# Performance work log

Measured on AMD Instinct MI355X. Metric: run time of the kernel, lower is better.

The kernel has to match this reference:

```python
"""Hybrid decoder layer: parallel head groups (RG-LRU | Mamba-2 SSD) + PEER channel mixer.

Input  x: (BATCH, SEQ, D_MODEL) float32.
Output  : (BATCH, SEQ, D_MODEL) = final RMSNorm of the residual stream after DEPTH layers.
Each layer:
  h = RMSNorm(x); p = h @ W_in (one combined projection, columns partitioned among head groups)
  group A (RG-LRU, 16 heads): conv4 -> block-diagonal gates -> linear recurrence (lax.scan) * gelu(gate)
  group B (Mamba-2 SSD, 16 heads, 2 B/C groups): conv4 on x/B/C -> silu -> chunked SSD scan + D skip
                            -> RMSNorm(y * silu(z))
  x = x + concat(A, B) @ W_out
  x = x + PEER(RMSNorm(x))   (8 retrieval heads, product keys, 128^2 single-neuron experts)
"""
import math
import jax, jax.numpy as jnp
from jax import lax
import numpy as np

D_MODEL = 2048
BATCH = 8
SEQ = 2048
DEPTH = 1

D_MIX = D_MODEL
CONV_WIDTH = 4
LRU_WIDTH = D_MIX // 2
LRU_HEADS = 16
LRU_HEAD_DIM = LRU_WIDTH // LRU_HEADS
LRU_C = 8.0
SSD_WIDTH = D_MIX - LRU_WIDTH
SSD_HEAD_DIM = 64
SSD_HEADS = SSD_WIDTH // SSD_HEAD_DIM
SSD_GROUPS = 2
SSD_STATE = 128
SSD_CHUNK = 128
SSD_CONV_DIM = SSD_WIDTH + 2 * SSD_GROUPS * SSD_STATE
IN_SPLITS = (LRU_WIDTH, LRU_WIDTH, SSD_WIDTH, SSD_CONV_DIM, SSD_HEADS)
IN_PROJ_DIM = sum(IN_SPLITS)
PEER_HEADS = 8
PEER_N_KEYS = 128
PEER_N_EXPERTS = PEER_N_KEYS * PEER_N_KEYS
PEER_QUERY_DIM = 256
PEER_HALF = PEER_QUERY_DIM // 2
PEER_TOPK = 16
PEER_TOKEN_BLOCK = 128
EPS = 1e-6


def rmsnorm(x, w):
    xf = x.astype(jnp.float32)
    y = xf * lax.rsqrt(jnp.mean(xf * xf, axis=-1, keepdims=True) + EPS)
    return (y * w.astype(jnp.float32)).astype(x.dtype)


def causal_depthwise_conv(x, w, b):
    c = x.shape[-1]
    y = lax.conv_general_dilated(
        x, w[:, None, :].astype(x.dtype), window_strides=(1,),
        padding=[(CONV_WIDTH - 1, 0)], dimension_numbers=('NWC', 'WIO', 'NWC'),
        feature_group_count=c)
    return y + b.astype(x.dtype)


def rglru(xb, wa, ba, wx, bx, lam):
    bsz, s, w = xb.shape
    xh = xb.reshape(bsz, s, LRU_HEADS, LRU_HEAD_DIM)
    r = jax.nn.sigmoid((jnp.einsum('bshi,hij->bshj', xh, wa).reshape(bsz, s, w) + ba).astype(jnp.float32))
    i = jax.nn.sigmoid((jnp.einsum('bshi,hij->bshj', xh, wx).reshape(bsz, s, w) + bx).astype(jnp.float32))
    log_a = -LRU_C * r * jax.nn.softplus(-lam.astype(jnp.float32))
    a = jnp.exp(log_a)
    b = jnp.sqrt(-jnp.expm1(2.0 * log_a)) * (i * xb.astype(jnp.float32))

    def step(h, ab):
        a_t, b_t = ab
        h = a_t * h + b_t
        return h, h

    _, hs = lax.scan(step, jnp.zeros((bsz, w), jnp.float32),
                     (a.transpose(1, 0, 2), b.transpose(1, 0, 2)))
    return hs.transpose(1, 0, 2).astype(xb.dtype)


def segsum(x):
    t = x.shape[-1]
    xx = jnp.broadcast_to(x[..., None], x.shape + (t,))
    xx = jnp.where(jnp.tril(jnp.ones((t, t), bool), -1), xx, 0.0)
    ss = jnp.cumsum(xx, axis=-2)
    return jnp.where(jnp.tril(jnp.ones((t, t), bool), 0), ss, -jnp.inf)


def ssd_chunked(x, dt, a, bm, cm):
    bsz, s, h, p = x.shape
    nc = s // SSD_CHUNK
    rep = h // SSD_GROUPS
    bh = jnp.repeat(bm, rep, axis=2).reshape(bsz, nc, SSD_CHUNK, h, SSD_STATE)
    ch = jnp.repeat(cm, rep, axis=2).reshape(bsz, nc, SSD_CHUNK, h, SSD_STATE)
    xc = (x * dt[..., None]).reshape(bsz, nc, SSD_CHUNK, h, p)
    adt = (a * dt).reshape(bsz, nc, SSD_CHUNK, h).transpose(0, 3, 1, 2)
    a_cs = jnp.cumsum(adt, axis=-1)
    lmat = jnp.exp(segsum(adt))
    scores = jnp.einsum('bclhn,bcshn->bhcls', ch, bh) * lmat
    y_diag = jnp.einsum('bhcls,bcshp->bclhp', scores, xc)
    decay_states = jnp.exp(a_cs[..., -1:] - a_cs)
    states = jnp.einsum('bclhn,bhcl,bclhp->bchpn', bh, decay_states, xc)
    states = jnp.concatenate([jnp.zeros_like(states[:, :1]), states], axis=1)
    chunk_decay = jnp.exp(segsum(jnp.pad(a_cs[..., -1], ((0, 0), (0, 0), (1, 0)))))
    states = jnp.einsum('bhzc,bchpn->bzhpn', chunk_decay, states)[:, :-1]
    y_off = jnp.einsum('bclhn,bchpn,bhcl->bclhp', ch, states, jnp.exp(a_cs))
    return (y_diag + y_off).reshape(bsz, s, h, p)


def peer(h, wq, sub_keys, u, v):
    bsz, s, d = h.shape
    q = (h @ wq).astype(jnp.float32).reshape(bsz, s, PEER_HEADS, 2, PEER_HALF)
    sc = jnp.einsum('bshkd,hknd->bshkn', q, sub_keys.astype(jnp.float32))
    s1, i1 = lax.top_k(sc[..., 0, :], PEER_TOPK)
    s2, i2 = lax.top_k(sc[..., 1, :], PEER_TOPK)
    cand_s = (s1[..., :, None] + s2[..., None, :]).reshape(bsz, s, PEER_HEADS, PEER_TOPK * PEER_TOPK)
    cand_i = (i1[..., :, None] * PEER_N_KEYS + i2[..., None, :]).reshape(bsz, s, PEER_HEADS, PEER_TOPK * PEER_TOPK)
    top_s, top_pos = lax.top_k(cand_s, PEER_TOPK)
    idx = jnp.take_along_axis(cand_i, top_pos, axis=-1)
    g = jax.nn.softmax(top_s, axis=-1)
    n_blocks = (bsz * s) // PEER_TOKEN_BLOCK
    hb = h.reshape(n_blocks, PEER_TOKEN_BLOCK, d)
    ib = idx.reshape(n_blocks, PEER_TOKEN_BLOCK, PEER_HEADS * PEER_TOPK)
    gb = g.astype(h.dtype).reshape(n_blocks, PEER_TOKEN_BLOCK, PEER_HEADS * PEER_TOPK)

    def block(args):
        hx, ix, gx = args
        u_sel = jnp.take(u, ix, axis=0)
        act = jax.nn.gelu(jnp.einsum('tkd,td->tk', u_sel, hx))
        v_sel = jnp.take(v, ix, axis=0)
        return jnp.einsum('tk,tkd->td', gx * act, v_sel)

    out = lax.map(block, (hb, ib, gb))
    return out.reshape(bsz, s, d)


def setup_inputs(seed: int = 0) -> dict:
    key = jax.random.key(seed)
    ks = jax.random.split(key, 32)
    f32 = jnp.float32

    def nrm(k, shape, scale):
        return jax.random.normal(k, shape, f32) * scale

    def gain(k, shape):
        return 1.0 + 0.02 * jax.random.normal(k, shape, f32)

    a8 = jax.random.uniform(ks[10], (DEPTH, LRU_WIDTH), f32, 0.9, 0.999)
    sig = a8 ** (1.0 / LRU_C)
    lru_lambda = jnp.log(sig) - jnp.log1p(-sig)
    dt0 = jnp.exp(jax.random.uniform(ks[13], (DEPTH, SSD_HEADS), f32, math.log(1e-3), math.log(1e-1)))
    ssd_dt_bias = dt0 + jnp.log(-jnp.expm1(-dt0))
    ssd_a_log = jnp.log(jax.random.uniform(ks[14], (DEPTH, SSD_HEADS), f32, 1.0, 16.0))
    return {
        'x': nrm(ks[0], (BATCH, SEQ, D_MODEL), 1.0),
        'norm_mix_w': gain(ks[1], (DEPTH, D_MODEL)),
        'w_in': nrm(ks[2], (DEPTH, D_MODEL, IN_PROJ_DIM), D_MODEL ** -0.5),
        'lru_conv_w': nrm(ks[3], (DEPTH, CONV_WIDTH, LRU_WIDTH), CONV_WIDTH ** -0.5),
        'lru_conv_b': nrm(ks[4], (DEPTH, LRU_WIDTH), 0.02),
        'lru_wa': nrm(ks[5], (DEPTH, LRU_HEADS, LRU_HEAD_DIM, LRU_HEAD_DIM), LRU_HEAD_DIM ** -0.5),
        'lru_ba': nrm(ks[6], (DEPTH, LRU_WIDTH), 0.02),
        'lru_wx': nrm(ks[7], (DEPTH, LRU_HEADS, LRU_HEAD_DIM, LRU_HEAD_DIM), LRU_HEAD_DIM ** -0.5),
        'lru_bx': nrm(ks[8], (DEPTH, LRU_WIDTH), 0.02),
        'lru_lambda': lru_lambda,
        'ssd_conv_w': nrm(ks[11], (DEPTH, CONV_WIDTH, SSD_CONV_DIM), CONV_WIDTH ** -0.5),
        'ssd_conv_b': nrm(ks[12], (DEPTH, SSD_CONV_DIM), 0.02),
        'ssd_dt_bias': ssd_dt_bias,
        'ssd_a_log': ssd_a_log,
        'ssd_d': gain(ks[15], (DEPTH, SSD_HEADS)),
        'ssd_norm_w': gain(ks[16], (DEPTH, SSD_WIDTH)),
        'w_out': nrm(ks[17], (DEPTH, D_MIX, D_MODEL), D_MIX ** -0.5),
        'norm_ffn_w': gain(ks[18], (DEPTH, D_MODEL)),
        'peer_wq': nrm(ks[19], (DEPTH, D_MODEL, PEER_HEADS * PEER_QUERY_DIM), D_MODEL ** -0.5),
        'peer_sub_keys': nrm(ks[20], (DEPTH, PEER_HEADS, 2, PEER_N_KEYS, PEER_HALF), PEER_HALF ** -0.5),
        'peer_u': nrm(ks[21], (DEPTH, PEER_N_EXPERTS, D_MODEL), D_MODEL ** -0.5),
        'peer_v': nrm(ks[22], (DEPTH, PEER_N_EXPERTS, D_MODEL), 0.1),
        'norm_final_w': gain(ks[23], (D_MODEL,)),
    }


def reference(x, norm_mix_w, w_in, lru_conv_w, lru_conv_b, lru_wa, lru_ba, lru_wx, lru_bx,
              lru_lambda, ssd_conv_w, ssd_conv_b, ssd_dt_bias, ssd_a_log, ssd_d, ssd_norm_w,
              w_out, norm_ffn_w, peer_wq, peer_sub_keys, peer_u, peer_v, norm_final_w):
    bsz, s, _ = x.shape
    split_at = [int(v) for v in np.cumsum(IN_SPLITS)[:-1]]
    for l in range(DEPTH):
        h = rmsnorm(x, norm_mix_w[l])
        proj = h @ w_in[l]
        lru_x, lru_gate, ssd_z, ssd_xbc, ssd_dt = jnp.split(proj, split_at, axis=-1)
        xl = causal_depthwise_conv(lru_x, lru_conv_w[l], lru_conv_b[l])
        y_lru = rglru(xl, lru_wa[l], lru_ba[l], lru_wx[l], lru_bx[l], lru_lambda[l]) * jax.nn.gelu(lru_gate)
        xbc = jax.nn.silu(causal_depthwise_conv(ssd_xbc, ssd_conv_w[l], ssd_conv_b[l]))
        xs, bm, cm = jnp.split(xbc, [SSD_WIDTH, SSD_WIDTH + SSD_GROUPS * SSD_STATE], axis=-1)
        xs_h = xs.astype(jnp.float32).reshape(bsz, s, SSD_HEADS, SSD_HEAD_DIM)
        dt = jax.nn.softplus(ssd_dt.astype(jnp.float32) + ssd_dt_bias[l].astype(jnp.float32))
        a = -jnp.exp(ssd_a_log[l].astype(jnp.float32))
        y = ssd_chunked(xs_h, dt, a,
                        bm.astype(jnp.float32).reshape(bsz, s, SSD_GROUPS, SSD_STATE),
                        cm.astype(jnp.float32).reshape(bsz, s, SSD_GROUPS, SSD_STATE))
        y = y + ssd_d[l].astype(jnp.float32)[:, None] * xs_h
        y = y.reshape(bsz, s, SSD_WIDTH).astype(x.dtype)
        y_ssd = rmsnorm(y * jax.nn.silu(ssd_z), ssd_norm_w[l])
        x = x + jnp.concatenate([y_lru, y_ssd], axis=-1) @ w_out[l]
        h = rmsnorm(x, norm_ffn_w[l])
        x = x + peer(h, peer_wq[l], peer_sub_keys[l], peer_u[l], peer_v[l])
    return rmsnorm(x, norm_final_w)
```

## Files before the change

### kernel.hip

```cpp
#include <hip/hip_runtime.h>
#include <hip/hip_cooperative_groups.h>
#include <cstdio>
namespace cg = cooperative_groups;

#ifndef DBL_PHASE
#define DBL_PHASE -1
#endif
#ifndef SINGLE_LAUNCH
#define SINGLE_LAUNCH 1
#endif

typedef unsigned short bf16_t;
typedef short bf16x8 __attribute__((ext_vector_type(8)));
typedef float f32x4 __attribute__((ext_vector_type(4)));
typedef unsigned u32x4 __attribute__((ext_vector_type(4)));
typedef unsigned u32x2 __attribute__((ext_vector_type(2)));
typedef __bf16 bf2_t __attribute__((ext_vector_type(2)));

#define T_TOK 16384
#define DM 2048
#define LDP 4736
#define NPAD1 4864
#define NTHR 512
#define HTHR 256
#define SMEM_HALF 73728
#define SMEM_BYTES 147456
#define EPSV 1e-6f
#define MIB ((size_t)1 << 20)

#define OFF_XB (0 * MIB)
#define OFF_PROJ (64 * MIB)
#define OFF_X1B (64 * MIB)
#define OFF_Q (128 * MIB)
#define OFF_IDX (192 * MIB)
#define OFF_G (200 * MIB)
#define OFF_HLOC (212 * MIB)
#define OFF_CUMA (276 * MIB)
#define OFF_YPART (340 * MIB)
#define OFF_ST (372 * MIB)
#define OFF_WINT (436 * MIB)
#define OFF_WOUTT (455 * MIB)
#define OFF_WQT (463 * MIB)
#define OFF_WAT (471 * MIB)
#define OFF_WXT (471 * MIB + 131072)
#define OFF_KEYSB (471 * MIB + 262144)
#define OFF_RS1 (472 * MIB)
#define OFF_ACS (472 * MIB + 65536)
#define OFF_LCARRY (OFF_ACS + MIB)
#define OFF_SSQ (OFF_LCARRY + 524288)
#define OFF_SSQ2 (OFF_SSQ + MIB)
#define OFF_SCALES (OFF_SSQ2 + 2 * MIB)

struct Params {
  const float *x, *norm_mix_w, *w_in, *lru_conv_w, *lru_conv_b, *lru_wa, *lru_ba, *lru_wx, *lru_bx, *lru_lambda;
  const float *ssd_conv_w, *ssd_conv_b, *ssd_dt_bias, *ssd_a_log, *ssd_d, *ssd_norm_w, *w_out, *norm_ffn_w, *peer_wq;
  const float *peer_sub_keys, *peer_u, *peer_v, *norm_final_w;
  float* out;
  unsigned char* ws;
  int phase_lo, phase_hi, coop, pad0;
};

__device__ __forceinline__ unsigned pk2(float lo, float hi) {
  unsigned r;
  asm("v_cvt_pk_bf16_f32 %0, %1, %2" : "=v"(r) : "v"(lo), "v"(hi));
  return r;
}
__device__ __forceinline__ float bf2f(bf16_t v) { return __uint_as_float(((unsigned)v) << 16); }
__device__ __forceinline__ float bflo(unsigned u) { return __uint_as_float(u << 16); }
__device__ __forceinline__ float bfhi(unsigned u) { return __uint_as_float(u & 0xffff0000u); }
__device__ __forceinline__ float wave_sum(float v) {
#pragma unroll
  for (int o = 32; o > 0; o >>= 1) v += __shfl_xor(v, o);
  return v;
}
__device__ __forceinline__ float sigmoid_(float x) { return 1.f / (1.f + __expf(-x)); }
__device__ __forceinline__ float silu_(float x) { return x * sigmoid_(x); }
__device__ __forceinline__ float gelu_(float x) {
  float u = 0.7978845608028654f * (x + 0.044715f * x * x * x);
  return x * sigmoid_(2.f * u);
}
__device__ __forceinline__ float softplus_(float x) { return fmaxf(x, 0.f) + log1pf(__expf(-fabsf(x))); }
__device__ __forceinline__ f32x4 mfma16(bf16x8 a, bf16x8 b, f32x4 c) {
  return __builtin_amdgcn_mfma_f32_16x16x32_bf16(a, b, c, 0, 0, 0);
}
__device__ __forceinline__ bf16x8 as_frag(u32x4 v) { return __builtin_bit_cast(bf16x8, v); }
__device__ __forceinline__ int sw256(int row, int chunk) { return row * 256 + ((chunk ^ (row & 15)) << 4); }
__device__ __forceinline__ int sw128(int row, int chunk) { return row * 128 + ((chunk ^ ((row >> 1) & 7)) << 4); }

__device__ __forceinline__ float rs_from_ssq2(const float* ssq2, int row) {
  const f32x4* pp = (const f32x4*)(ssq2 + (size_t)row * 32);
  float s = 0.f;
#pragma unroll
  for (int i = 0; i < 8; ++i) { f32x4 v = pp[i]; s += v[0] + v[1] + v[2] + v[3]; }
  return rsqrtf(s * (1.f / 2048.f) + EPSV);
}
__device__ __forceinline__ float rs_from_ssq(const float* ssq, int row) {
  const f32x4* pp = (const f32x4*)(ssq + (size_t)row * 16);
  float s = 0.f;
#pragma unroll
  for (int i = 0; i < 4; ++i) { f32x4 v = pp[i]; s += v[0] + v[1] + v[2] + v[3]; }
  return rsqrtf(s * (1.f / 1024.f) + EPSV);
}

__device__ void transpose_tile(const float* __restrict__ src, int ld_src, int r0, int c0, int c_valid,
                               bf16_t* __restrict__ dst, int ld_dst, const float* __restrict__ scale, int scale_from,
                               float* tile, bool valid) {
  const int tid = threadIdx.x & 255;
  {
    const int j = tid & 63, i0 = tid >> 6;
#pragma unroll 4
    for (int ii = 0; ii < 16; ++ii) {
      const int i = i0 + 4 * ii;
      float v = 0.f;
      if (valid && c0 + j < c_valid) {
        v = src[(size_t)(r0 + i) * ld_src + c0 + j];
        if (scale != nullptr && (r0 + i) >= scale_from) v *= scale[r0 + i - scale_from];
      }
      tile[i * 65 + j] = v;
    }
  }
  __syncthreads();
  {
    const int i = tid & 63, j0 = tid >> 6;
#pragma unroll 4
    for (int jj = 0; jj < 16; ++jj) {
      const int j = j0 + 4 * jj;
      if (valid) dst[(size_t)(c0 + j) * ld_dst + r0 + i] = (bf16_t)(pk2(tile[i * 65 + j], 0.f) & 0xffffu);
    }
  }
  __syncthreads();
}

__device__ void phase_prep(const Params& p, unsigned char* smem) {
  const int tid = threadIdx.x, lane = tid & 63, wid = tid >> 6, hb = tid >> 8;
// ... 216 lines not shown
      PG8_BAR; PG8_WAIT_L(0); PG8_MMA(1, 0, At, B0); PG8_BAR; PG8_SCHED;\
      PG8_STAGE(PG8_SB(0, 1), b2 + hstep);\
      PG8_WAIT_V(6); PG8_BAR; PG8_MMA(1, 1, At, B1); PG8_BAR;\
      PG8_LDB(B0, 1, 0); PG8_SCHED; PG8_LDA(At, 1, 0); PG8_STAGE(PG8_SA(0, 1), a2 + hstep);\
      PG8_WAIT_L(8); PG8_BAR; PG8_WAIT_L(0); PG8_MMA(0, 0, At, B0); PG8_BAR; PG8_SCHED;\
      PG8_LDB(B1, 1, 1); PG8_STAGE(PG8_SB(1, 0), b3);\
      PG8_BAR; PG8_WAIT_L(0); PG8_MMA(0, 1, At, B1); PG8_BAR;\
      PG8_LDA(At, 1, 1); PG8_STAGE(PG8_SA(1, 0), a3);\
      PG8_BAR; PG8_WAIT_L(0); PG8_MMA(1, 0, At, B0); PG8_BAR; PG8_SCHED;\
      PG8_STAGE(PG8_SB(1, 1), b3 + hstep);\
      PG8_WAIT_V(6); PG8_BAR; PG8_MMA(1, 1, At, B1); PG8_BAR;\
}
    if (Epi::MID) {
      for (int t = 0; t < 16; t += 2) PG8_ITER(t)
      E.mid(acc, cur, wr, fr);
      for (int t = 16; t < nt; t += 2) PG8_ITER(t)
    } else {
      for (int t = 0; t < nt; t += 2) PG8_ITER(t)
    }
#undef PG8_ITER
    E(acc, cur, wr, wc, fr, fq);
    if (!has_next) break;
#pragma unroll
    for (int a = 0; a < 2; ++a)
#pragma unroll
      for (int b = 0; b < 2; ++b)
#pragma unroll
        for (int m = 0; m < 4; ++m)
#pragma unroll
          for (int n = 0; n < 2; ++n) acc[a][b][m][n] = (f32x4){0.f, 0.f, 0.f, 0.f};
    cur = nxt; cA = nA; cB = nB; ++ui;
  }
  PG8_WAIT_V(0);
  if (wr == 0) PG8_BAR;
  PG8_BAR;
#undef PG8_KX
#undef PG8_SA
#undef PG8_SB
#undef PG8_STAGE
#undef PG8_LDA
#undef PG8_LDB
#undef PG8_MMA
#undef PG8_WAIT_V
#undef PG8_WAIT_L
#undef PG8_BAR
#undef PG8_SCHED
}
}

__device__ __forceinline__ void conv8(const bf16_t* __restrict__ proj, int t, int tt_in_seq, int col,
                                      const float* __restrict__ cw, int ld_w, const float* __restrict__ cb, int ch,
                                      float* o) {
  f32x4 b0 = *(const f32x4*)(cb + ch), b1 = *(const f32x4*)(cb + ch + 4);
  o[0] = b0[0]; o[1] = b0[1]; o[2] = b0[2]; o[3] = b0[3];
  o[4] = b1[0]; o[5] = b1[1]; o[6] = b1[2]; o[7] = b1[3];
#pragma unroll
  for (int k = 0; k < 4; ++k) {
    if (tt_in_seq - 3 + k >= 0) {
      u32x4 v = *(const u32x4*)(proj + (size_t)(t - 3 + k) * LDP + col);
      f32x4 w0 = *(const f32x4*)(cw + k * ld_w + ch), w1 = *(const f32x4*)(cw + k * ld_w + ch + 4);
      o[0] += w0[0] * bflo(v[0]); o[1] += w0[1] * bfhi(v[0]);
      o[2] += w0[2] * bflo(v[1]); o[3] += w0[3] * bfhi(v[1]);
      o[4] += w1[0] * bflo(v[2]); o[5] += w1[1] * bfhi(v[2]);
      o[6] += w1[2] * bflo(v[3]); o[7] += w1[3] * bfhi(v[3]);
    }
  }
}
__device__ __forceinline__ void conv4(const bf16_t* __restrict__ proj, int t, int tt_in_seq, int col,
                                      const float* __restrict__ cw, int ld_w, const float* __restrict__ cb, int ch,
                                      float* o) {
  f32x4 b0 = *(const f32x4*)(cb + ch);
  o[0] = b0[0]; o[1] = b0[1]; o[2] = b0[2]; o[3] = b0[3];
#pragma unroll
  for (int k = 0; k < 4; ++k) {
    if (tt_in_seq - 3 + k >= 0) {
      u32x2 v = *(const u32x2*)(proj + (size_t)(t - 3 + k) * LDP + col);
      f32x4 w0 = *(const f32x4*)(cw + k * ld_w + ch);
      o[0] += w0[0] * bflo(v[0]); o[1] += w0[1] * bfhi(v[0]);
      o[2] += w0[2] * bflo(v[1]); o[3] += w0[3] * bfhi(v[1]);
    }
  }
}
__device__ __forceinline__ bf16x8 cfrag(const Params& p, const bf16_t* proj, int t, int tseq, int g, int n8) {
  float o[8];
  const int ch = 1280 + g * 128 + n8;
  conv8(proj, t, tseq, 3072 + ch, p.ssd_conv_w, 1536, p.ssd_conv_b, ch, o);
#pragma unroll
  for (int i = 0; i < 8; ++i) o[i] = silu_(o[i]);
  u32x4 r = {pk2(o[0], o[1]), pk2(o[2], o[3]), pk2(o[4], o[5]), pk2(o[6], o[7])};
  return as_frag(r);
}

__device__ void lru_local_unit(const Params& p, unsigned char* smem, int unit) {
  const int tid = threadIdx.x & 255, lane = tid & 63, wid = tid >> 6, l15 = lane & 15, q4 = lane >> 4;
  const int hh = unit & 15, c = (unit >> 4) & 15, b = unit >> 8;
  const int t0 = b * 2048 + c * 128, ch0 = hh * 64;
  unsigned char* ws = p.ws;
  const bf16_t* proj = (const bf16_t*)(ws + OFF_PROJ);
  float* R1 = (float*)smem;
  float* R2 = (float*)(smem + 33536);
  float* R3 = (float*)(smem + 33536 + 32768);
#pragma unroll 11
  for (int e = tid; e < 131 * 64; e += HTHR) {
    const int r = e >> 6, j = e & 63, tt = r - 3;
    float v = 0.f;
    if (c * 128 + tt >= 0) v = bf2f(proj[(size_t)(t0 + tt) * LDP + ch0 + j]);
    R1[e] = v;
  }
  __syncthreads();
  {
    const int j = tid & 63;
    const float cb = p.lru_conv_b[ch0 + j];
    const float w0 = p.lru_conv_w[0 * 1024 + ch0 + j], w1 = p.lru_conv_w[1 * 1024 + ch0 + j],
                w2 = p.lru_conv_w[2 * 1024 + ch0 + j], w3 = p.lru_conv_w[3 * 1024 + ch0 + j];
#pragma unroll 8
    for (int tt = tid >> 6; tt < 128; tt += 4) {
      R2[tt * 64 + j] = cb + w0 * R1[tt * 64 + j] + w1 * R1[(tt + 1) * 64 + j] + w2 * R1[(tt + 2) * 64 + j] +
                        w3 * R1[(tt + 3) * 64 + j];
    }
  }
  __syncthreads();
  {
    const bf16_t* waT = (const bf16_t*)(ws + OFF_WAT) + (size_t)hh * 4096;
    const bf16_t* wxT = (const bf16_t*)(ws + OFF_WXT) + (size_t)hh * 4096;
    f32x4 aa[2][4], ax[2][4];
#pragma unroll
    for (int i = 0; i < 2; ++i)
#pragma unroll
      for (int j = 0; j < 4; ++j) { aa[i][j] = (f32x4){0, 0, 0, 0}; ax[i][j] = (f32x4){0, 0, 0, 0}; }
#pragma unroll
    for (int ks = 0; ks < 2; ++ks) {
      bf16x8 af[2];
#pragma unroll
      for (int mi = 0; mi < 2; ++mi) {
        const float* src = R2 + (wid * 32 + mi * 16 + l15) * 64 + ks * 32 + q4 * 8;
        f32x4 v0 = *(const f32x4*)src, v1 = *(const f32x4*)(src + 4);
        u32x4 r = {pk2(v0[0], v0[1]), pk2(v0[2], v0[3]), pk2(v1[0], v1[1]), pk2(v1[2], v1[3])};
        af[mi] = as_frag(r);
      }
#pragma unroll
      for (int ni = 0; ni < 4; ++ni) {
        const size_t wo = (size_t)(ni * 16 + l15) * 64 + ks * 32 + q4 * 8;
        bf16x8 ba = as_frag(*(const u32x4*)(waT + wo));
        bf16x8 bx = as_frag(*(const u32x4*)(wxT + wo));
#pragma unroll
        for (int mi = 0; mi < 2; ++mi) {
          aa[mi][ni] = mfma16(af[mi], ba, aa[mi][ni]);
          ax[mi][ni] = mfma16(af[mi], bx, ax[mi][ni]);
        }
      }
    }
#pragma unroll
    for (int ni = 0; ni < 4; ++ni) {
      const int j = ni * 16 + l15;
      const float ba = p.lru_ba[ch0 + j], bx = p.lru_bx[ch0 + j];
      const float lam = p.lru_lambda[ch0 + j];
      const float spl = -8.f * log1pf(__expf(-lam));
#pragma unroll
      for (int mi = 0; mi < 2; ++mi)
#pragma unroll
        for (int r = 0; r < 4; ++r) {
          const int tt = wid * 32 + mi * 16 + q4 * 4 + r;
          const float rg = sigmoid_(aa[mi][ni][r] + ba);
          const float ig = sigmoid_(ax[mi][ni][r] + bx);
          const float log_a = spl * rg;
          const float av = __expf(log_a);
          const float xl = R2[tt * 64 + j];
          const float bv = sqrtf(fmaxf(-expm1f(2.f * log_a), 0.f)) * (ig * xl);
          R1[tt * 64 + j] = av;
          R2[tt * 64 + j] = bv;
        }
    }
  }
  __syncthreads();
  {
    const int j = tid & 63, seg = tid >> 6;
    float h = 0.f, Ac = 1.f;
#pragma unroll 4
    for (int s = 0; s < 32; ++s) {
      const int tt = seg * 32 + s;
      const float a = R1[tt * 64 + j], bb = R2[tt * 64 + j];
      h = a * h + bb;
      Ac *= a;
      R2[tt * 64 + j] = h;
      R1[tt * 64 + j] = Ac;
    }
    R3[seg * 64 + j] = h;
    R3[256 + seg * 64 + j] = Ac;
    __syncthreads();
    float cin = 0.f, Ain = 1.f;
    for (int s2 = 0; s2 < seg; ++s2) {
      cin = R3[256 + s2 * 64 + j] * cin + R3[s2 * 64 + j];
      Ain *= R3[256 + s2 * 64 + j];
    }
    float* hloc = (float*)(ws + OFF_HLOC);
    float* cumA = (float*)(ws + OFF_CUMA);
#pragma unroll 4
    for (int s = 0; s < 32; ++s) {
      const int tt = seg * 32 + s;
      const float hl = R2[tt * 64 + j] + R1[tt * 64 + j] * cin;
      const float Al = R1[tt * 64 + j] * Ain;
      hloc[(size_t)(t0 + tt) * 1024 + ch0 + j] = hl;
      cumA[(size_t)(t0 + tt) * 1024 + ch0 + j] = Al;
    }
  }
  __syncthreads();
}

__device__ void ssd_local_unit(const Params& p, unsigned char* smem, int unit) {
  const int tid = threadIdx.x & 255, lane = tid & 63, wid = tid >> 6, l15 = lane & 15, q4 = lane >> 4;
  const int hh = unit & 15, c = (unit >> 4) & 15, b = unit >> 8, g = hh >> 3;
  const int t0 = b * 2048 + c * 128, ts0 = c * 128;
  unsigned char* ws = p.ws;
  const bf16_t* proj = (const bf16_t*)(ws + OFF_PROJ);
  unsigned char* Bm = smem;
  unsigned char* XT = smem + 32768;
  unsigned char* Pw = smem + 49152 + wid * 4096;
  float* dts = (float*)(smem + 65536);
  float* acs = dts + 128;
  float* adt = acs + 128;
  if (tid < 128) {
    const float raw = bf2f(proj[(size_t)(t0 + tid) * LDP + 4608 + hh]);
    const float dtv = softplus_(raw + p.ssd_dt_bias[hh]);
    dts[tid] = dtv;
    adt[tid] = -__expf(p.ssd_a_log[hh]) * dtv;
  }
  __syncthreads();
  if (tid < 128) {
    float s = 0.f;
    for (int k = 0; k <= tid; ++k) s += adt[k];
    acs[tid] = s;
    ((float*)(ws + OFF_ACS))[(size_t)(t0 + tid) * 16 + hh] = s;
  }
  {
    const int chunk = tid & 15;
    const int ch = 1024 + g * 128 + chunk * 8;
#pragma unroll 4
    for (int i = 0; i < 8; ++i) {
      const int tt = (tid >> 4) + 16 * i;
      float o[8];
      conv8(proj, t0 + tt, ts0 + tt, 3072 + ch, p.ssd_conv_w, 1536, p.ssd_conv_b, ch, o);
#pragma unroll
      for (int e = 0; e < 8; ++e) o[e] = silu_(o[e]);
      u32x4 r = {pk2(o[0], o[1]), pk2(o[2], o[3]), pk2(o[4], o[5]), pk2(o[6], o[7])};
      *(u32x4*)(Bm + sw256(tt, chunk)) = r;
    }
  }
  __syncthreads();
  {
    const int pp = tid & 63;
    const int ch = hh * 64 + pp;
    const float cb = p.ssd_conv_b[ch];
    const float w0 = p.ssd_conv_w[ch], w1 = p.ssd_conv_w[1536 + ch], w2 = p.ssd_conv_w[2 * 1536 + ch],
                w3 = p.ssd_conv_w[3 * 1536 + ch];
#pragma unroll 2
    for (int i = 0; i < 4; ++i) {
      const int chunk = (tid >> 6) * 4 + i;
      const int tt0 = chunk * 8;
      float xv[11];
#pragma unroll
      for (int k = 0; k < 11; ++k) {
        const int tt = tt0 - 3 + k;
        xv[k] = (ts0 + tt >= 0) ? bf2f(proj[(size_t)(t0 + tt) * LDP + 3072 + ch]) : 0.f;
      }
      float o[8];
#pragma unroll
      for (int e = 0; e < 8; ++e) {
        const float cv = cb + w0 * xv[e] + w1 * xv[e + 1] + w2 * xv[e + 2] + w3 * xv[e + 3];
        o[e] = silu_(cv) * dts[tt0 + e];
      }
      u32x4 r = {pk2(o[0], o[1]), pk2(o[2], o[3]), pk2(o[4], o[5]), pk2(o[6], o[7])};
      *(u32x4*)(XT + sw256(pp, chunk)) = r;
    }
  }
  __syncthreads();
  bf16_t* ypart = (bf16_t*)(ws + OFF_YPART);
  const float Dh = p.ssd_d[hh];
#pragma unroll 1
  for (int mt = 0; mt < 2; ++mt) {
    const int M = wid * 2 + mt;
    const int lrow = M * 16 + l15;
    bf16x8 cf[4];
#pragma unroll
    for (int ks = 0; ks < 4; ++ks) cf[ks] = cfrag(p, proj, t0 + lrow, ts0 + lrow, g, ks * 32 + q4 * 8);
    const float acl = acs[lrow];
    const int ntmax = M | 1;
#pragma unroll 1
    for (int nt = 0; nt <= ntmax; ++nt) {
      f32x4 a4 = (f32x4){0, 0, 0, 0};
      if (nt <= M) {
#pragma unroll
        for (int ks = 0; ks < 4; ++ks) {
          bf16x8 bfr = *(const bf16x8*)(Bm + sw256(nt * 16 + l15, ks * 4 + q4));
          a4 = mfma16(bfr, cf[ks], a4);
        }
      }
      float pv[4];
#pragma unroll
      for (int r = 0; r < 4; ++r) {
        const int s = nt * 16 + q4 * 4 + r;
        pv[r] = (s <= lrow) ? a4[r] * __expf(acl - acs[s]) : 0.f;
      }
      u32x2 o = {pk2(pv[0], pv[1]), pk2(pv[2], pv[3])};
      const int chunk = nt * 2 + (q4 >> 1);
      *(u32x2*)(Pw + sw256(l15, chunk) + (q4 & 1) * 8) = o;
    }
    f32x4 ya[4];
#pragma unroll
    for (int pt = 0; pt < 4; ++pt) ya[pt] = (f32x4){0, 0, 0, 0};
    const int ksmax = M >> 1;
#pragma unroll 1
    for (int ks = 0; ks <= ksmax; ++ks) {
      bf16x8 pf = *(const bf16x8*)(Pw + sw256(l15, ks * 4 + q4));
#pragma unroll
      for (int pt = 0; pt < 4; ++pt) {
        bf16x8 xf = *(const bf16x8*)(XT + sw256(pt * 16 + l15, ks * 4 + q4));
        ya[pt] = mfma16(xf, pf, ya[pt]);
      }
    }
#pragma unroll
    for (int pt = 0; pt < 4; ++pt) {
      const int pc = pt * 16 + q4 * 4;
      const int ch = hh * 64 + pc;
      float xo[4];
      conv4(proj, t0 + lrow, ts0 + lrow, 3072 + ch, p.ssd_conv_w, 1536, p.ssd_conv_b, ch, xo);
      float y0 = ya[pt][0] + Dh * silu_(xo[0]), y1 = ya[pt][1] + Dh * silu_(xo[1]);
      float y2 = ya[pt][2] + Dh * silu_(xo[2]), y3 = ya[pt][3] + Dh * silu_(xo[3]);
      u32x2 o = {pk2(y0, y1), pk2(y2, y3)};
      *(u32x2*)(ypart + (size_t)(t0 + lrow) * 1024 + ch) = o;
    }
  }
  {
    f32x4 sa[2][4];
#pragma unroll
    for (int i = 0; i < 2; ++i)
#pragma unroll
      for (int j = 0; j < 4; ++j) sa[i][j] = (f32x4){0, 0, 0, 0};
    const float aend = acs[127];
#pragma unroll 1
    for (int ks = 0; ks < 4; ++ks) {
      float dec[8];
#pragma unroll
      for (int e = 0; e < 8; ++e) dec[e] = __expf(aend - acs[ks * 32 + q4 * 8 + e]);
      bf16x8 bd[2];
#pragma unroll
      for (int ni = 0; ni < 2; ++ni) {
        const int n = wid * 32 + ni * 16 + l15;
        float v[8];
#pragma unroll
        for (int e = 0; e < 8; ++e) {
          const int l = ks * 32 + q4 * 8 + e;
          const bf16_t raw = *(const bf16_t*)(Bm + sw256(l, n >> 3) + (n & 7) * 2);
          v[e] = bf2f(raw) * dec[e];
        }
        u32x4 r = {pk2(v[0], v[1]), pk2(v[2], v[3]), pk2(v[4], v[5]), pk2(v[6], v[7])};
        bd[ni] = as_frag(r);
      }
#pragma unroll
      for (int pt = 0; pt < 4; ++pt) {
        bf16x8 xf = *(const bf16x8*)(XT + sw256(pt * 16 + l15, ks * 4 + q4));
#pragma unroll
        for (int ni = 0; ni < 2; ++ni) sa[ni][pt] = mfma16(bd[ni], xf, sa[ni][pt]);
      }
    }
    float* St = (float*)(ws + OFF_ST) + (size_t)((b * 16 + c) * 16 + hh) * 8192;
#pragma unroll
    for (int ni = 0; ni < 2; ++ni)
#pragma unroll
      for (int pt = 0; pt < 4; ++pt) {
        const int pr = pt * 16 + l15, n = wid * 32 + ni * 16 + q4 * 4;
        *(f32x4*)(St + pr * 128 + n) = sa[ni][pt];
      }
  }
  __syncthreads();
}

__device__ void phase_carry(const Params& p) {
  unsigned char* ws = p.ws;
  const int gt = blockIdx.x * NTHR + threadIdx.x, ng = gridDim.x * NTHR;
  const float* hloc = (const float*)(ws + OFF_HLOC);
  const float* cumA = (const float*)(ws + OFF_CUMA);
  float* lcarry = (float*)(ws + OFF_LCARRY);
  for (int i = gt; i < 8192; i += ng) {
    const int b = i >> 10, ch = i & 1023;
    float ca[16], hl[16];
#pragma unroll
    for (int c = 0; c < 16; ++c) {
      const size_t tl = (size_t)(b * 2048 + c * 128 + 127) * 1024 + ch;
      ca[c] = cumA[tl];
      hl[c] = hloc[tl];
    }
    float carry = 0.f;
#pragma unroll
    for (int c = 0; c < 16; ++c) {
      lcarry[(size_t)(b * 16 + c) * 1024 + ch] = carry;
      carry = ca[c] * carry + hl[c];
    }
  }
  const float* acsG = (const float*)(ws + OFF_ACS);
  float* St = (float*)(ws + OFF_ST);
  for (int i = gt; i < 128 * 2048; i += ng) {
    const int bh = i >> 11, e4 = i & 2047, b = bh >> 4, hh = bh & 15;
    f32x4 tmp[16];
    float Ad[16];
#pragma unroll
    for (int c = 0; c < 16; ++c) {
      Ad[c] = __expf(acsG[(size_t)(b * 2048 + c * 128 + 127) * 16 + hh]);
      tmp[c] = *(const f32x4*)(St + (size_t)((b * 16 + c) * 16 + hh) * 8192 + e4 * 4);
    }
    f32x4 s = (f32x4){0, 0, 0, 0};
// ... 430 lines not shown
      for (int gi = 0; gi < 64 / GROWS; ++gi) {
        const int j0 = gi * GROWS;
        if (gi + 1 < 64 / GROWS) {
#pragma unroll
          for (int k = 0; k < GROWS; ++k) {
            const int e = __builtin_amdgcn_readlane(idv, j0 + GROWS + k);
            rr[(gi + 1) & 1][k] = *(const u32x4*)(vb + (size_t)e * 1024 + lane * 16);
          }
        }
#pragma unroll
        for (int sub = 0; sub < GROWS / 4; ++sub) {
          const int W4 = __builtin_amdgcn_readlane(pkv, j0 + 4 * sub);
#pragma unroll
          for (int m = 0; m < 4; ++m) {
            unsigned lo[4], hi[4];
#pragma unroll
            for (int k = 0; k < 4; ++k) {
              const unsigned w = rr[gi & 1][sub * 4 + k][m];
              lo[k] = w & 0x0f0f0f0fu;
              hi[k] = (w >> 4) & 0x0f0f0f0fu;
            }
            {
              const unsigned p01l = __builtin_amdgcn_perm(lo[1], lo[0], 0x05010400u), p01h = __builtin_amdgcn_perm(lo[1], lo[0], 0x07030602u);
              const unsigned p23l = __builtin_amdgcn_perm(lo[3], lo[2], 0x05010400u), p23h = __builtin_amdgcn_perm(lo[3], lo[2], 0x07030602u);
              acc[m * 8 + 0] = __builtin_amdgcn_sdot4((int)__builtin_amdgcn_perm(p23l, p01l, 0x05040100u), W4, acc[m * 8 + 0], false);
              acc[m * 8 + 1] = __builtin_amdgcn_sdot4((int)__builtin_amdgcn_perm(p23l, p01l, 0x07060302u), W4, acc[m * 8 + 1], false);
              acc[m * 8 + 2] = __builtin_amdgcn_sdot4((int)__builtin_amdgcn_perm(p23h, p01h, 0x05040100u), W4, acc[m * 8 + 2], false);
              acc[m * 8 + 3] = __builtin_amdgcn_sdot4((int)__builtin_amdgcn_perm(p23h, p01h, 0x07060302u), W4, acc[m * 8 + 3], false);
            }
            {
              const unsigned p01l = __builtin_amdgcn_perm(hi[1], hi[0], 0x05010400u), p01h = __builtin_amdgcn_perm(hi[1], hi[0], 0x07030602u);
              const unsigned p23l = __builtin_amdgcn_perm(hi[3], hi[2], 0x05010400u), p23h = __builtin_amdgcn_perm(hi[3], hi[2], 0x07030602u);
              acc[m * 8 + 4] = __builtin_amdgcn_sdot4((int)__builtin_amdgcn_perm(p23l, p01l, 0x05040100u), W4, acc[m * 8 + 4], false);
              acc[m * 8 + 5] = __builtin_amdgcn_sdot4((int)__builtin_amdgcn_perm(p23l, p01l, 0x07060302u), W4, acc[m * 8 + 5], false);
              acc[m * 8 + 6] = __builtin_amdgcn_sdot4((int)__builtin_amdgcn_perm(p23h, p01h, 0x05040100u), W4, acc[m * 8 + 6], false);
              acc[m * 8 + 7] = __builtin_amdgcn_sdot4((int)__builtin_amdgcn_perm(p23h, p01h, 0x07060302u), W4, acc[m * 8 + 7], false);
            }
          }
        }
      }
    }
    float val[32];
    float ss = 0.f;
    const int off8 = 8 * wsumq;
#pragma unroll
    for (int q = 0; q < 8; ++q) {
      f32x4 v = *(const f32x4*)(orow + q * 4);
#pragma unroll
      for (int k = 0; k < 4; ++k) {
        val[q * 4 + k] = sw * (float)(acc[q * 4 + k] - off8) + v[k];
        ss += val[q * 4 + k] * val[q * 4 + k];
      }
    }
    ss = wave_sum(ss);
    const float rs3 = rsqrtf(ss * (1.f / 2048.f) + EPSV);
#pragma unroll
    for (int q = 0; q < 8; ++q) {
      f32x4 wf = *(const f32x4*)(p.norm_final_w + lane * 32 + q * 4);
      f32x4 o = {val[q * 4 + 0] * rs3 * wf[0], val[q * 4 + 1] * rs3 * wf[1], val[q * 4 + 2] * rs3 * wf[2],
                 val[q * 4 + 3] * rs3 * wf[3]};
      *(f32x4*)(orow + q * 4) = o;
    }
  }
}

__global__ void __launch_bounds__(NTHR, 2) fwd_kernel(Params p) {
  __shared__ __attribute__((aligned(16))) unsigned char smem[SMEM_BYTES];
  cg::grid_group grid = cg::this_grid();
  unsigned char* ws = p.ws;
  const int hb = threadIdx.x >> 8;
  unsigned char* hsm = smem + hb * SMEM_HALF;
#define PHASE_ON(n) (p.phase_lo <= (n) && (n) <= p.phase_hi)
#define PHASE_SYNC(n) if (p.coop && PHASE_ON(n) && (n) < p.phase_hi) grid.sync();
  if (PHASE_ON(0)) phase_prep(p, smem);
  PHASE_SYNC(0)
  if (PHASE_ON(1)) {
    pg8::Gemm g{(const bf16_t*)(ws + OFF_XB), (const bf16_t*)(ws + OFF_WINT), T_TOK, NPAD1, 2048};
    pg8::SimpleOrder S; S.init(T_TOK, NPAD1, gridDim.x, blockIdx.x);
    pg8::Epi1 E{(const float*)(ws + OFF_RS1), (bf16_t*)(ws + OFF_PROJ)};
    pg8::gemm_phase<pg8::Epi1, pg8::SimpleOrder, 0>((PG8_LAS unsigned char*)smem, g, S, E);
  }
  PHASE_SYNC(1)
  if (PHASE_ON(2)) {
    for (int u0 = blockIdx.x * 2; u0 < 2048; u0 += gridDim.x * 2) ssd_local_unit(p, hsm, u0 + hb);
    for (int u0 = blockIdx.x * 2; u0 < 2048; u0 += gridDim.x * 2) lru_local_unit(p, hsm, u0 + hb);
  }
  PHASE_SYNC(2)
  if (PHASE_ON(3)) phase_carry(p);
  PHASE_SYNC(3)
  if (PHASE_ON(4)) phase_mix_final(p);
  PHASE_SYNC(4)
  if (PHASE_ON(5)) {
    pg8::Gemm g{(const bf16_t*)(ws + OFF_XB), (const bf16_t*)(ws + OFF_WOUTT), T_TOK, 2048, 2048};
    pg8::SimpleOrder S; S.init(T_TOK, 2048, gridDim.x, blockIdx.x);
    pg8::Epi2 E{p.x, p.out, (bf16_t*)(ws + OFF_X1B), (float*)(ws + OFF_SSQ2), (const float*)(ws + OFF_SSQ)};
    pg8::gemm_phase<pg8::Epi2, pg8::SimpleOrder, 16>((PG8_LAS unsigned char*)smem, g, S, E);
  }
  PHASE_SYNC(5)
  if (PHASE_ON(6)) {
    pg8::Gemm g{(const bf16_t*)(ws + OFF_X1B), (const bf16_t*)(ws + OFF_WQT), T_TOK, 2048, 2048};
    pg8::SimpleOrder S; S.init(T_TOK, 2048, gridDim.x, blockIdx.x);
    pg8::Epi3 E{(const float*)(ws + OFF_SSQ2), (bf16_t*)(ws + OFF_Q)};
    pg8::gemm_phase<pg8::Epi3, pg8::SimpleOrder, 0>((PG8_LAS unsigned char*)smem, g, S, E);
    convert_uv(p);
  }
  PHASE_SYNC(6)
  if (PHASE_ON(7)) {
    for (int u = blockIdx.x * 2 + hb; u < 2048; u += gridDim.x * 2) topk_unit(p, hsm, u);
  }
  PHASE_SYNC(7)
  if (PHASE_ON(8)) phase_gather(p);
}

extern "C" void kernel_launch(void* const* d_in, const int* in_sizes, int n_in, void* d_out, int out_size,
                              void* d_ws, size_t ws_size, hipStream_t stream) {
  Params p{};
  const float** fp = (const float**)&p;
  for (int i = 0; i < 23; ++i) fp[i] = (const float*)d_in[i];
  p.out = (float*)d_out;
  p.ws = (unsigned char*)d_ws;
  static int grid_blocks = 0;
  if (!grid_blocks) {
    int dev = 0, cus = 0, per_cu = 0;
    hipGetDevice(&dev);
    hipDeviceGetAttribute(&cus, hipDeviceAttributeMultiprocessorCount, dev);
    hipOccupancyMaxActiveBlocksPerMultiprocessor(&per_cu, fwd_kernel, NTHR, 0);
    if (per_cu < 1) per_cu = 1;
    if (per_cu > 1) per_cu = 1;
    grid_blocks = cus * per_cu;
  }
#if SINGLE_LAUNCH
  p.phase_lo = 0; p.phase_hi = 8; p.coop = 1;
  void* args[] = {&p};
  hipError_t e = hipLaunchCooperativeKernel((void*)fwd_kernel, dim3(grid_blocks), dim3(NTHR), args, 0, stream);
  if (e != hipSuccess) fprintf(stderr, "cooperative launch failed: %s (grid %d)\n", hipGetErrorString(e), grid_blocks);
#else
  for (int ph = 0; ph <= 8; ++ph) {
    p.phase_lo = ph; p.phase_hi = ph; p.coop = 0;
    hipLaunchKernelGGL(fwd_kernel, dim3(grid_blocks), dim3(NTHR), 0, stream, p);
  }
#endif
}
```

Before: 2.432 ms.

## Precompute SSD conv+silu activations once in a grid-wide prepass

Adds a prepass that computes the causal conv4 plus silu for the SSD x, B and C channels once per token and writes them as bf16 to workspace buffers. The SSD local units then read these activations instead of recomputing the convolution, which was done redundantly per head and per output fragment. This costs an extra grid sync and extra global memory traffic for writing and reading the activation buffers. It also risks workspace overlap, since the new buffers are placed at offsets that may alias existing regions.

```diff
diff --git a/kernel.hip b/kernel.hip
--- a/kernel.hip
+++ b/kernel.hip
@@ -50,6 +50,9 @@
 #define OFF_SSQ (OFF_LCARRY + 524288)
 #define OFF_SSQ2 (OFF_SSQ + MIB)
 #define OFF_SCALES (OFF_SSQ2 + 2 * MIB)
+#define OFF_XACT (0 * MIB)
+#define OFF_BACT (32 * MIB)
+#define OFF_CACT (478 * MIB)
 
 struct Params {
   const float *x, *norm_mix_w, *w_in, *lru_conv_w, *lru_conv_b, *lru_wa, *lru_ba, *lru_wx, *lru_bx, *lru_lambda;
@@ -432,13 +435,25 @@
   }
 }
 __device__ __forceinline__ bf16x8 cfrag(const Params& p, const bf16_t* proj, int t, int tseq, int g, int n8) {
-  float o[8];
-  const int ch = 1280 + g * 128 + n8;
-  conv8(proj, t, tseq, 3072 + ch, p.ssd_conv_w, 1536, p.ssd_conv_b, ch, o);
-#pragma unroll
-  for (int i = 0; i < 8; ++i) o[i] = silu_(o[i]);
-  u32x4 r = {pk2(o[0], o[1]), pk2(o[2], o[3]), pk2(o[4], o[5]), pk2(o[6], o[7])};
-  return as_frag(r);
+  const bf16_t* cact = (const bf16_t*)(p.ws + OFF_CACT);
+  return as_frag(*(const u32x4*)(cact + (size_t)t * 256 + g * 128 + n8));
+}
+__device__ void conv_prepass(const Params& p) {
+  unsigned char* ws = p.ws;
+  const bf16_t* proj = (const bf16_t*)(ws + OFF_PROJ);
+  bf16_t* xact = (bf16_t*)(ws + OFF_XACT);
+  bf16_t* bact = (bf16_t*)(ws + OFF_BACT);
+  bf16_t* cact = (bf16_t*)(ws + OFF_CACT);
+  for (int i = blockIdx.x * NTHR + threadIdx.x; i < T_TOK * 192; i += gridDim.x * NTHR) {
+    const int t = i / 192, ch = (i - t * 192) * 8;
+    float o[8];
+    conv8(proj, t, t & 2047, 3072 + ch, p.ssd_conv_w, 1536, p.ssd_conv_b, ch, o);
+#pragma unroll
+    for (int e = 0; e < 8; ++e) o[e] = silu_(o[e]);
+    u32x4 r = {pk2(o[0], o[1]), pk2(o[2], o[3]), pk2(o[4], o[5]), pk2(o[6], o[7])};
+    bf16_t* dst = ch < 1024 ? xact + (size_t)t * 1024 + ch : (ch < 1280 ? bact + (size_t)t * 256 + (ch - 1024) : cact + (size_t)t * 256 + (ch - 1280));
+    *(u32x4*)dst = r;
+  }
 }
 
 __device__ void lru_local_unit(const Params& p, unsigned char* smem, int unit) {
@@ -583,42 +598,26 @@
     ((float*)(ws + OFF_ACS))[(size_t)(t0 + tid) * 16 + hh] = s;
   }
   {
+    const bf16_t* bact = (const bf16_t*)(ws + OFF_BACT);
     const int chunk = tid & 15;
-    const int ch = 1024 + g * 128 + chunk * 8;
-#pragma unroll 4
+#pragma unroll
     for (int i = 0; i < 8; ++i) {
       const int tt = (tid >> 4) + 16 * i;
-      float o[8];
-      conv8(proj, t0 + tt, ts0 + tt, 3072 + ch, p.ssd_conv_w, 1536, p.ssd_conv_b, ch, o);
-#pragma unroll
-      for (int e = 0; e < 8; ++e) o[e] = silu_(o[e]);
-      u32x4 r = {pk2(o[0], o[1]), pk2(o[2], o[3]), pk2(o[4], o[5]), pk2(o[6], o[7])};
-      *(u32x4*)(Bm + sw256(tt, chunk)) = r;
+      *(u32x4*)(Bm + sw256(tt, chunk)) = *(const u32x4*)(bact + (size_t)(t0 + tt) * 256 + g * 128 + chunk * 8);
     }
   }
   __syncthreads();
+  const bf16_t* xact = (const bf16_t*)(ws + OFF_XACT);
   {
     const int pp = tid & 63;
     const int ch = hh * 64 + pp;
-    const float cb = p.ssd_conv_b[ch];
-    const float w0 = p.ssd_conv_w[ch], w1 = p.ssd_conv_w[1536 + ch], w2 = p.ssd_conv_w[2 * 1536 + ch],
-                w3 = p.ssd_conv_w[3 * 1536 + ch];
-#pragma unroll 2
+#pragma unroll
     for (int i = 0; i < 4; ++i) {
       const int chunk = (tid >> 6) * 4 + i;
       const int tt0 = chunk * 8;
-      float xv[11];
-#pragma unroll
-      for (int k = 0; k < 11; ++k) {
-        const int tt = tt0 - 3 + k;
-        xv[k] = (ts0 + tt >= 0) ? bf2f(proj[(size_t)(t0 + tt) * LDP + 3072 + ch]) : 0.f;
-      }
       float o[8];
 #pragma unroll
-      for (int e = 0; e < 8; ++e) {
-        const float cv = cb + w0 * xv[e] + w1 * xv[e + 1] + w2 * xv[e + 2] + w3 * xv[e + 3];
-        o[e] = silu_(cv) * dts[tt0 + e];
-      }
+      for (int e = 0; e < 8; ++e) o[e] = bf2f(xact[(size_t)(t0 + tt0 + e) * 1024 + ch]) * dts[tt0 + e];
       u32x4 r = {pk2(o[0], o[1]), pk2(o[2], o[3]), pk2(o[4], o[5]), pk2(o[6], o[7])};
       *(u32x4*)(XT + sw256(pp, chunk)) = r;
     }
@@ -672,10 +671,9 @@
     for (int pt = 0; pt < 4; ++pt) {
       const int pc = pt * 16 + q4 * 4;
       const int ch = hh * 64 + pc;
-      float xo[4];
-      conv4(proj, t0 + lrow, ts0 + lrow, 3072 + ch, p.ssd_conv_w, 1536, p.ssd_conv_b, ch, xo);
-      float y0 = ya[pt][0] + Dh * silu_(xo[0]), y1 = ya[pt][1] + Dh * silu_(xo[1]);
-      float y2 = ya[pt][2] + Dh * silu_(xo[2]), y3 = ya[pt][3] + Dh * silu_(xo[3]);
+      const u32x2 xv = *(const u32x2*)(xact + (size_t)(t0 + lrow) * 1024 + ch);
+      float y0 = ya[pt][0] + Dh * bflo(xv[0]), y1 = ya[pt][1] + Dh * bfhi(xv[0]);
+      float y2 = ya[pt][2] + Dh * bflo(xv[1]), y3 = ya[pt][3] + Dh * bfhi(xv[1]);
       u32x2 o = {pk2(y0, y1), pk2(y2, y3)};
       *(u32x2*)(ypart + (size_t)(t0 + lrow) * 1024 + ch) = o;
     }
@@ -1272,6 +1270,8 @@
   }
   PHASE_SYNC(1)
   if (PHASE_ON(2)) {
+    conv_prepass(p);
+    if (p.coop) grid.sync();
     for (int u0 = blockIdx.x * 2; u0 < 2048; u0 += gridDim.x * 2) ssd_local_unit(p, hsm, u0 + hb);
     for (int u0 = blockIdx.x * 2; u0 < 2048; u0 += gridDim.x * 2) lru_local_unit(p, hsm, u0 + hb);
   }
```

After: 2.344 ms. 1.04x faster.
